# Optimization experiments

Measured on AMD Instinct MI355X. Metric: run time of the kernel, lower is better.

## Reference

```python
import math
import jax, jax.numpy as jnp
from jax import lax


D_MODEL = 1024
BATCH = 4
SEQ = 8192
DEPTH = 2

A_HEADS = 4
A_HEAD_DIM = 64
A_V_DIM = 2 * A_HEAD_DIM
A_WIDTH = A_HEADS * A_V_DIM
A_COLS = 3 * A_WIDTH
R_HEAD = 64
R_WIDTH = D_MODEL - A_WIDTH
R_HEADS = R_WIDTH // R_HEAD
N_DIR = 2
DECAY_LORA = 64
ICL_LORA = 64
GATE_LORA = 128
R_COLS = 3 * R_WIDTH + N_DIR * (DECAY_LORA + ICL_LORA) + GATE_LORA
R_SPLITS = (R_WIDTH, 2 * R_WIDTH, 3 * R_WIDTH,
            3 * R_WIDTH + N_DIR * DECAY_LORA,
            3 * R_WIDTH + N_DIR * (DECAY_LORA + ICL_LORA))
IN_COLS = A_COLS + R_COLS
D_FF = 4 * D_MODEL
ROPE_THETA = 10000.0
Q_BLOCK = 128
NORM_EPS = 1e-6
SUBLN_EPS = 1e-5
GN_EPS = 64e-5
N_MOD = 6


def rmsnorm(x, g, eps=NORM_EPS):
    x32 = x.astype(jnp.float32)
    y = x32 * lax.rsqrt(jnp.mean(x32 * x32, axis=-1, keepdims=True) + eps)
    return (y * g.astype(jnp.float32)).astype(x.dtype)


def rope_tables(seq, dim):
    inv = 1.0 / (ROPE_THETA ** (jnp.arange(0, dim, 2, dtype=jnp.float32) / dim))
    ang = jnp.arange(seq, dtype=jnp.float32)[:, None] * inv[None, :]
    return jnp.cos(ang), jnp.sin(ang)


def apply_rope(t, cos, sin):
    t32 = t.astype(jnp.float32)
    half = t.shape[-1] // 2
    t1, t2 = t32[..., :half], t32[..., half:]
    c = cos[None, :, None, None, :]
    s = sin[None, :, None, None, :]
    return jnp.concatenate([t1 * c - t2 * s, t1 * s + t2 * c], axis=-1).astype(t.dtype)


def diff_attention(zq, zk, zv, lam_q1, lam_k1, lam_q2, lam_k2, subln_w, lam_init):
    f32 = jnp.float32
    B, S, _ = zq.shape
    q = zq.reshape(B, S, A_HEADS, 2, A_HEAD_DIM)
    k = zk.reshape(B, S, A_HEADS, 2, A_HEAD_DIM)
    v = zv.reshape(B, S, A_HEADS, A_V_DIM)
    cos, sin = rope_tables(S, A_HEAD_DIM)
    q = apply_rope(q, cos, sin)
    k = apply_rope(k, cos, sin)
    lam = (jnp.exp(jnp.sum(lam_q1.astype(f32) * lam_k1.astype(f32)))
           - jnp.exp(jnp.sum(lam_q2.astype(f32) * lam_k2.astype(f32))) + lam_init)
    n_blocks = S // Q_BLOCK
    qb = q.reshape(B, n_blocks, Q_BLOCK, A_HEADS, 2, A_HEAD_DIM).swapaxes(0, 1)
    scale = A_HEAD_DIM ** -0.5

    def block(q_blk):
        s = jnp.einsum('bqhcd,bkhcd->bhcqk', q_blk, k).astype(f32) * scale
        p = jax.nn.softmax(s, axis=-1)
        w = p[:, :, 0] - lam * p[:, :, 1]
        return jnp.einsum('bhqk,bkhe->bqhe', w.astype(v.dtype), v)

    o = lax.map(block, qb)
    o = o.swapaxes(0, 1).reshape(B, S, A_HEADS, A_V_DIM).astype(f32)
    o = o * lax.rsqrt(jnp.mean(o * o, axis=-1, keepdims=True) + SUBLN_EPS)
    o = o * subln_w.astype(f32) * (1.0 - lam_init)
    return o.reshape(B, S, A_WIDTH).astype(zq.dtype)


def centred_shift_mix(z, mu):
    zp = jnp.pad(z, ((0, 0), (1, 1), (0, 0)))
    nb = 0.5 * (zp[:, :-2] + zp[:, 2:])
    return z + mu.astype(z.dtype) * (nb - z)


def rwkv7_step(state, inp):
    r_t, w_t, k_t, v_t, kk_t, a_t = inp
    sa = jnp.einsum('dbhvk,dbhk->dbhv', state, kk_t)
    state = (state * w_t[..., None, :]
             - sa[..., :, None] * (kk_t * a_t)[..., None, :]
             + v_t[..., :, None] * k_t[..., None, :])
    y = jnp.einsum('dbhvk,dbhk->dbhv', state, r_t)
    return state, y


def rwkv7_bidirectional(z, mu, w0, w2, a0, a2, g2, k_k, k_a, r_k, lnx_w, lnx_b):
    f32 = jnp.float32
    B, S, _ = z.shape
    z = centred_shift_mix(z, mu)
    r, k, v, zd, za, zg = jnp.split(z.astype(f32), R_SPLITS, axis=-1)
    zd = zd.reshape(B, S, N_DIR, DECAY_LORA)
    za = za.reshape(B, S, N_DIR, ICL_LORA)
    wl = w0.astype(f32) + jnp.einsum('bsdr,drc->bsdc', jnp.tanh(zd), w2.astype(f32))
    wl = -jax.nn.softplus(-wl) - 0.5
    decay = jnp.exp(-jnp.exp(wl))
    a = jax.nn.sigmoid(a0.astype(f32) + jnp.einsum('bsdr,drc->bsdc', za, a2.astype(f32)))
    g = jnp.einsum('bsr,rc->bsc', jax.nn.sigmoid(zg), g2.astype(f32))
    heads = lambda t: t.reshape(t.shape[:-1] + (R_HEADS, R_HEAD))
    kk = heads(k * k_k.astype(f32))
    kk = kk / jnp.maximum(jnp.sqrt(jnp.sum(kk * kk, axis=-1, keepdims=True)), 1e-12)
    kd = k[:, :, None, :] * (1.0 + (a - 1.0) * k_a.astype(f32))
    rh, vh = heads(r), heads(v)
    decay_h, a_h, kd_h = heads(decay), heads(a), heads(kd)

    def dir_shared(t):
        return jnp.stack([t, jnp.flip(t, 1)], 0).transpose(2, 0, 1, 3, 4)

    def dir_own(t):
        return jnp.stack([t[:, :, 0], jnp.flip(t[:, :, 1], 1)], 0).transpose(2, 0, 1, 3, 4)

    xs = (dir_shared(rh), dir_own(decay_h), dir_own(kd_h),
          dir_shared(vh), dir_shared(kk), dir_own(a_h))
    state0 = jnp.zeros((N_DIR, B, R_HEADS, R_HEAD, R_HEAD), f32)
    _, ys = lax.scan(rwkv7_step, state0, xs)
    y = (ys[:, 0] + jnp.flip(ys[:, 1], 0)).transpose(1, 0, 2, 3)
    mean = jnp.mean(y, axis=-1, keepdims=True)
    var = jnp.mean(jnp.square(y - mean), axis=-1, keepdims=True)
    y = ((y - mean) * lax.rsqrt(var + GN_EPS)).reshape(B, S, R_WIDTH)
    y = y * lnx_w.astype(f32) + lnx_b.astype(f32)
    bonus = jnp.sum(rh[:, :, None] * kd_h * r_k.astype(f32), axis=-1, keepdims=True) * vh[:, :, None]
    y = y + jnp.sum(bonus, axis=2).reshape(B, S, R_WIDTH)
    return (y * g).astype(z.dtype)


def setup_inputs(seed: int = 0) -> dict:
    key = jax.random.key(seed)
    ks = iter(jax.random.split(key, 32))
    L, D, f32 = DEPTH, D_MODEL, jnp.float32

    def nrm(shape, scale):
        return jax.random.normal(next(ks), shape, f32) * scale

    x = nrm((BATCH, SEQ, D), 1.0)
    c = nrm((BATCH, D), 1.0)
    w_ada = nrm((L, D, N_MOD * D), 0.5 * D ** -0.5)
    b_ada = nrm((L, N_MOD * D), 0.02)
    norm1 = 1.0 + nrm((L, D), 0.02)
    norm2 = 1.0 + nrm((L, D), 0.02)
    w_in = nrm((L, D, IN_COLS), D ** -0.5)
    w_out = nrm((L, D, D), D ** -0.5)
    lam_q1 = nrm((L, A_HEAD_DIM), 0.1)
    lam_k1 = nrm((L, A_HEAD_DIM), 0.1)
    lam_q2 = nrm((L, A_HEAD_DIM), 0.1)
    lam_k2 = nrm((L, A_HEAD_DIM), 0.1)
    subln_w = 1.0 + nrm((L, A_V_DIM), 0.02)
    tshift_mu = jax.random.uniform(next(ks), (L, R_COLS), f32)
    ramp = (jnp.arange(R_WIDTH, dtype=f32) / (R_WIDTH - 1)) ** 0.9
    decay_w0 = (-6.0 + 5.0 * ramp + 0.5)[None, None, :] + nrm((L, N_DIR, R_WIDTH), 0.3)
    decay_w2 = nrm((L, N_DIR, DECAY_LORA, R_WIDTH), 0.5 * DECAY_LORA ** -0.5)
    icl_a0 = nrm((L, N_DIR, R_WIDTH), 0.3)
    icl_a2 = nrm((L, N_DIR, ICL_LORA, R_WIDTH), ICL_LORA ** -0.5)
    gate_g2 = nrm((L, GATE_LORA, R_WIDTH), GATE_LORA ** -0.5)
    k_k = 0.85 + nrm((L, R_WIDTH), 0.05)
    k_a = 1.0 + nrm((L, R_WIDTH), 0.05)
    r_k = nrm((L, R_HEADS, R_HEAD), 0.1)
    lnx_w = 1.0 + nrm((L, R_WIDTH), 0.02)
    lnx_b = nrm((L, R_WIDTH), 0.02)
    w_up = nrm((L, D, D_FF), D ** -0.5)
    w_down = nrm((L, D_FF, D), D_FF ** -0.5)
    norm_f = 1.0 + nrm((D,), 0.02)
    return {'x': x, 'c': c, 'w_ada': w_ada, 'b_ada': b_ada, 'norm1': norm1, 'norm2': norm2,
            'w_in': w_in, 'w_out': w_out, 'lam_q1': lam_q1, 'lam_k1': lam_k1,
            'lam_q2': lam_q2, 'lam_k2': lam_k2, 'subln_w': subln_w, 'tshift_mu': tshift_mu,
            'decay_w0': decay_w0, 'decay_w2': decay_w2, 'icl_a0': icl_a0, 'icl_a2': icl_a2,
            'gate_g2': gate_g2, 'k_k': k_k, 'k_a': k_a, 'r_k': r_k, 'lnx_w': lnx_w,
            'lnx_b': lnx_b, 'w_up': w_up, 'w_down': w_down, 'norm_f': norm_f}


def reference(x, c, w_ada, b_ada, norm1, norm2, w_in, w_out, lam_q1, lam_k1, lam_q2, lam_k2,
              subln_w, tshift_mu, decay_w0, decay_w2, icl_a0, icl_a2, gate_g2, k_k, k_a, r_k,
              lnx_w, lnx_b, w_up, w_down, norm_f):
    for l in range(DEPTH):
        lam_init = 0.8 - 0.6 * math.exp(-0.3 * l)
        mod = jax.nn.silu(c) @ w_ada[l] + b_ada[l]
        sh1, sc1, gt1, sh2, sc2, gt2 = [m[:, None, :] for m in jnp.split(mod, N_MOD, axis=-1)]
        h = rmsnorm(x, norm1[l]) * (1.0 + sc1) + sh1
        proj = jnp.einsum('bsd,dc->bsc', h, w_in[l])
        zq = proj[..., :A_WIDTH]
        zk = proj[..., A_WIDTH:2 * A_WIDTH]
        zv = proj[..., 2 * A_WIDTH:A_COLS]
        zr = proj[..., A_COLS:]
        att = diff_attention(zq, zk, zv, lam_q1[l], lam_k1[l], lam_q2[l], lam_k2[l],
                             subln_w[l], lam_init)
        rec = rwkv7_bidirectional(zr, tshift_mu[l], decay_w0[l], decay_w2[l], icl_a0[l],
                                  icl_a2[l], gate_g2[l], k_k[l], k_a[l], r_k[l],
                                  lnx_w[l], lnx_b[l])
        mix = jnp.einsum('bsd,de->bse', jnp.concatenate([att, rec], axis=-1), w_out[l])
        x = x + gt1 * mix
        h = rmsnorm(x, norm2[l]) * (1.0 + sc2) + sh2
        u = jnp.square(jax.nn.relu(jnp.einsum('bsd,df->bsf', h, w_up[l])))
        x = x + gt2 * jnp.einsum('bsf,fd->bsd', u, w_down[l])
    return rmsnorm(x, norm_f)
```

## Files before the change

kernel.hip:

```cpp
#include <hip/hip_runtime.h>
#include <hip/hip_bf16.h>
#include <hip/hip_cooperative_groups.h>
#include <cstdio>
#include <cmath>
namespace cg = cooperative_groups;

#define DEVI __device__ __forceinline__
using bf16 = __hip_bfloat16;
typedef short bf16x8 __attribute__((ext_vector_type(8)));
typedef short s16x4 __attribute__((ext_vector_type(4)));
typedef float f32x16 __attribute__((ext_vector_type(16)));
typedef float f32x4 __attribute__((ext_vector_type(4)));
typedef unsigned u32x4 __attribute__((ext_vector_type(4)));
typedef unsigned u32x2 __attribute__((ext_vector_type(2)));
typedef float f32x2 __attribute__((ext_vector_type(2)));

constexpr int NTOK = 32768, SEQ = 8192, DM = 1024, LDP = 3456, DFF = 4096;
constexpr int NTHR = 512;
constexpr size_t MiB = 1024 * 1024;
constexpr size_t OFF_WT_IN = 0;
constexpr size_t OFF_WT_OUT = OFF_WT_IN + (size_t)3456 * 1024 * 2;
constexpr size_t OFF_WT_UP = OFF_WT_OUT + (size_t)1024 * 1024 * 2;
constexpr size_t OFF_WT_DOWN = OFF_WT_UP + (size_t)4096 * 1024 * 2;
constexpr size_t OFF_W2T = OFF_WT_DOWN + (size_t)4096 * 1024 * 2;
// ... 132 lines not shown
    else if ((t -= 1024) < 1024) { src = p.w_down + (size_t)l * 4096 * 1024; dst = (bf16*)(wsb + OFF_WT_DOWN); K = 4096; N = 1024; }
    else if ((t -= 1024) < 16) { const int d = t >> 3; t &= 7; src = p.decay_w2 + (size_t)(l * 2 + d) * 64 * 512; dst = (bf16*)(wsb + OFF_W2T) + d * 512 * 64; K = 64; N = 512; }
    else if ((t -= 16) < 16) { const int d = t >> 3; t &= 7; src = p.icl_a2 + (size_t)(l * 2 + d) * 64 * 512; dst = (bf16*)(wsb + OFF_A2T) + d * 512 * 64; K = 64; N = 512; }
    else { t -= 16; src = p.gate_g2 + (size_t)l * 128 * 512; dst = (bf16*)(wsb + OFF_G2T); K = 128; N = 512; }
    const int nt = N / 64; const int kt = t / nt, ntile = t % nt;
    conv_tile(src, N, dst, K, kt * 64, ntile * 64, tile);
  }
}

DEVI void phase_norm(const float* __restrict__ xin, const float* __restrict__ g, const float* __restrict__ modl, int shoff, int scoff,
                     bf16* __restrict__ H) {
  const int tid = tid_opaque(), w = tid >> 6, lane = tid & 63;
  for (int row = blockIdx.x * 8 + w; row < NTOK; row += gridDim.x * 8) {
    const int b = row >> 13; f32x4 v[4]; float ss = 0;
#pragma unroll
    for (int j = 0; j < 4; ++j) { v[j] = *(const f32x4*)&xin[(size_t)row * DM + j * 256 + lane * 4]; ss += v[j][0] * v[j][0] + v[j][1] * v[j][1] + v[j][2] * v[j][2] + v[j][3] * v[j][3]; }
    ss = red64(ss);
    const float rstd = rsqrtf(ss * (1.f / 1024.f) + 1e-6f);
#pragma unroll
    for (int j = 0; j < 4; ++j) {
      const int col = j * 256 + lane * 4;
      const f32x4 g4 = *(const f32x4*)&g[col];
      const f32x4 sc4 = *(const f32x4*)&modl[b * 6144 + scoff + col];
      const f32x4 sh4 = *(const f32x4*)&modl[b * 6144 + shoff + col];
      float o[4];
#pragma unroll
      for (int e = 0; e < 4; ++e) o[e] = v[j][e] * rstd * g4[e] * (1.f + sc4[e]) + sh4[e];
      u32x2 pk = {cvtpk(o[0], o[1]), cvtpk(o[2], o[3])};
      *(u32x2*)&H[(size_t)row * DM + col] = pk;
    }
  }
}
DEVI void phase_final_norm(float* __restrict__ x, const float* __restrict__ g) {
  const int tid = tid_opaque(), w = tid >> 6, lane = tid & 63;
  for (int row = blockIdx.x * 8 + w; row < NTOK; row += gridDim.x * 8) {
    f32x4 v[4]; float ss = 0;
#pragma unroll
    for (int j = 0; j < 4; ++j) { v[j] = *(const f32x4*)&x[(size_t)row * DM + j * 256 + lane * 4]; ss += v[j][0] * v[j][0] + v[j][1] * v[j][1] + v[j][2] * v[j][2] + v[j][3] * v[j][3]; }
    ss = red64(ss);
    const float rstd = rsqrtf(ss * (1.f / 1024.f) + 1e-6f);
#pragma unroll
    for (int j = 0; j < 4; ++j) {
      const int col = j * 256 + lane * 4;
      const f32x4 g4 = *(const f32x4*)&g[col];
      f32x4 o = {v[j][0] * rstd * g4[0], v[j][1] * rstd * g4[1], v[j][2] * rstd * g4[2], v[j][3] * rstd * g4[3]};
#ifdef SANITIZE
      for (int e = 0; e < 4; ++e) if (!(fabsf(o[e]) < 1e30f)) o[e] = 0.f;
#endif
      *(f32x4*)&x[(size_t)row * DM + col] = o;
    }
  }
}

template <class Epi>
DEVI void gemm_tile(const bf16* __restrict__ A, int lda, const bf16* __restrict__ Bt, int ldb, int K, int m0, int n0, char* lds, Epi&& epi) {
  const int tid = tid_opaque(), wid = tid >> 6, lane = tid & 63, r32 = lane & 31, hi = lane >> 5;
  const int wm = wid >> 1, wn = wid & 1;
  char* As = lds; char* Bs = lds + 65536;
  f32x16 acc00 = {}, acc01 = {}, acc02 = {}, acc03 = {}, acc10 = {}, acc11 = {}, acc12 = {}, acc13 = {};
  const int lrow = tid >> 3, lch = tid & 7, gch = lch ^ ((lrow >> 1) & 7);
  const bf16* Ag = A + (size_t)(m0 + lrow) * lda + gch * 8;
  const bf16* Bg = Bt + (size_t)(n0 + lrow) * ldb + gch * 8;
#define GLDS(buf, k0) do { char* a_ = As + (buf) * 32768 + wid * 1024; char* b_ = Bs + (buf) * 32768 + wid * 1024; \
    _Pragma("unroll") for (int i_ = 0; i_ < 4; ++i_) { \
      __builtin_amdgcn_global_load_lds((const GAS unsigned*)(Ag + (size_t)(64 * i_) * lda + (k0)), (LAS unsigned*)(a_ + i_ * 8192), 16, 0, 0); \
      __builtin_amdgcn_global_load_lds((const GAS unsigned*)(Bg + (size_t)(64 * i_) * ldb + (k0)), (LAS unsigned*)(b_ + i_ * 8192), 16, 0, 0); } } while (0)
  const int KT = K >> 6;
  const int arow0 = wm * 64 + r32, arow1 = arow0 + 32, brow0 = wn * 128 + r32;
  const int asw = (arow0 >> 1) & 7;
  const int bsw = (brow0 >> 1) & 7;
  GLDS(0, 0); asm volatile("s_waitcnt vmcnt(0)" ::: "memory"); __syncthreads();
#pragma unroll 2
  for (int kt = 0; kt < KT; ++kt) {
    if (kt + 1 < KT) GLDS((kt + 1) & 1, (kt + 1) * 64);
    const char* Ab = As + (kt & 1) * 32768; const char* Bb = Bs + (kt & 1) * 32768;
#define FRAGS(KK, A0, A1, B0, B1, B2, B3) do { const int ch_ = (KK) * 2 + hi; \
      A0 = *(const bf16x8*)(Ab + arow0 * 128 + ((ch_ ^ asw) * 16)); A1 = *(const bf16x8*)(Ab + arow1 * 128 + ((ch_ ^ asw) * 16)); \
      B0 = *(const bf16x8*)(Bb + brow0 * 128 + ((ch_ ^ bsw) * 16)); B1 = *(const bf16x8*)(Bb + (brow0 + 32) * 128 + ((ch_ ^ bsw) * 16)); \
      B2 = *(const bf16x8*)(Bb + (brow0 + 64) * 128 + ((ch_ ^ bsw) * 16)); B3 = *(const bf16x8*)(Bb + (brow0 + 96) * 128 + ((ch_ ^ bsw) * 16)); } while (0)
#define MMAS(A0, A1, B0, B1, B2, B3) do { \
      acc00 = __builtin_amdgcn_mfma_f32_32x32x16_bf16(B0, A0, acc00, 0, 0, 0); acc01 = __builtin_amdgcn_mfma_f32_32x32x16_bf16(B1, A0, acc01, 0, 0, 0); \
      acc02 = __builtin_amdgcn_mfma_f32_32x32x16_bf16(B2, A0, acc02, 0, 0, 0); acc03 = __builtin_amdgcn_mfma_f32_32x32x16_bf16(B3, A0, acc03, 0, 0, 0); \
      acc10 = __builtin_amdgcn_mfma_f32_32x32x16_bf16(B0, A1, acc10, 0, 0, 0); acc11 = __builtin_amdgcn_mfma_f32_32x32x16_bf16(B1, A1, acc11, 0, 0, 0); \
      acc12 = __builtin_amdgcn_mfma_f32_32x32x16_bf16(B2, A1, acc12, 0, 0, 0); acc13 = __builtin_amdgcn_mfma_f32_32x32x16_bf16(B3, A1, acc13, 0, 0, 0); } while (0)
    {
      bf16x8 xa0, xa1, xb0, xb1, xb2, xb3, ya0, ya1, yb0, yb1, yb2, yb3;
      FRAGS(0, xa0, xa1, xb0, xb1, xb2, xb3);
      FRAGS(1, ya0, ya1, yb0, yb1, yb2, yb3); SBAR();
      MMAS(xa0, xa1, xb0, xb1, xb2, xb3); SBAR();
      FRAGS(2, xa0, xa1, xb0, xb1, xb2, xb3); SBAR();
      MMAS(ya0, ya1, yb0, yb1, yb2, yb3); SBAR();
      FRAGS(3, ya0, ya1, yb0, yb1, yb2, yb3); SBAR();
      MMAS(xa0, xa1, xb0, xb1, xb2, xb3); SBAR();
      MMAS(ya0, ya1, yb0, yb1, yb2, yb3);
    }
#undef FRAGS
#undef MMAS
    asm volatile("s_waitcnt vmcnt(0)" ::: "memory");
    __syncthreads();
  }
#undef GLDS
  const int mw = m0 + wm * 64 + r32, nw = n0 + wn * 128;
  epi(acc00, acc01, acc02, acc03, mw, nw, hi);
  epi(acc10, acc11, acc12, acc13, mw + 32, nw, hi);
}
DEVI u32x2 pk4(float a, float b, float c, float d) { u32x2 r = {cvtpk(a, b), cvtpk(c, d)}; return r; }

constexpr float ATT_SCALE = 0.125f;
constexpr float ATT_THR = 8.f;
constexpr int SHM_V = 64 * 128 * 2, SHM_K = 64 * 128 * 2;
#define KSWZ(row, colB) ((row) * 256 + ((colB) ^ (((row) & 7) << 4)))
DEVI void partialSM(f32x16& p0, f32x16& p1, float& m_reg, float& mn, float& alpha) {
  constexpr float C = ATT_SCALE * 1.4426950408889634f;
  float pmax = p0[0];
#pragma unroll
  for (int r = 1; r < 16; ++r) pmax = fmaxf(pmax, p0[r]);
#pragma unroll
  for (int r = 0; r < 16; ++r) pmax = fmaxf(pmax, p1[r]);
  { auto rr = __builtin_amdgcn_permlane32_swap(__float_as_uint(pmax), __float_as_uint(pmax), false, false);
    pmax = fmaxf(__uint_as_float(rr[0]), __uint_as_float(rr[1])); }
  if (__builtin_expect(__all(pmax - m_reg <= ATT_THR / ATT_SCALE), 1)) { mn = m_reg; alpha = 1.f; }
  else { mn = fmaxf(m_reg, pmax); alpha = __builtin_amdgcn_exp2f((m_reg - mn) * C); m_reg = mn; }
  const float mnC = -mn * C;
#pragma unroll
  for (int r = 0; r < 16; ++r) p0[r] = __builtin_amdgcn_exp2f(fmaf(p0[r], C, mnC));
#pragma unroll
  for (int r = 0; r < 16; ++r) p1[r] = __builtin_amdgcn_exp2f(fmaf(p1[r], C, mnC));
}
DEVI void finishSM(f32x16& p0, f32x16& p1, float alpha, float& l_reg, bf16x8& pa0, bf16x8& pa1, bf16x8& pa2, bf16x8& pa3) {
  float ps = 0;
#pragma unroll
  for (int r = 0; r < 16; ++r) ps += p0[r];
#pragma unroll
  for (int r = 0; r < 16; ++r) ps += p1[r];
  { auto rr = __builtin_amdgcn_permlane32_swap(__float_as_uint(ps), __float_as_uint(ps), false, false);
    ps = __uint_as_float(rr[0]) + __uint_as_float(rr[1]); }
  l_reg = l_reg * alpha + ps;
#define PK4(P, BASE, OUT) do { unsigned a0 = cvtpk(P[BASE + 0], P[BASE + 1]), a1 = cvtpk(P[BASE + 2], P[BASE + 3]);   \
    unsigned b0 = cvtpk(P[BASE + 4], P[BASE + 5]), b1 = cvtpk(P[BASE + 6], P[BASE + 7]);                              \
    auto r0 = __builtin_amdgcn_permlane32_swap(a0, b0, false, false); auto r1 = __builtin_amdgcn_permlane32_swap(a1, b1, false, false); \
    u32x4 w = {r0[0], r1[0], r0[1], r1[1]}; OUT = *reinterpret_cast<bf16x8*>(&w); } while (0)
  PK4(p0, 0, pa0); PK4(p0, 8, pa1); PK4(p1, 0, pa2); PK4(p1, 8, pa3);
#undef PK4
}
DEVI int v_st(int k, int c) { const int kk = (k & ~0xC) | ((k & 4) << 1) | ((k & 8) >> 1); return ((kk >> 3) * 4 + (c >> 5)) * 512 + ((kk & 7) * 32 + (c & 31)) * 2; }
DEVI int v_rd_base(int lane) { return ((lane & 3) << 3) | (((lane >> 2) & 3) << 6) | (((lane >> 4) & 1) << 5) | (((lane >> 5) & 1) << 8); }
constexpr int v_rd_off(int d0, int ks, int half) { return d0 * 512 + ks * 4096 + half * 2048; }
template <int OFF> DEVI s16x4 tr_read(int vb) {
  s16x4 r; asm volatile("ds_read_b64_tr_b16 %0, %1 offset:%2" : "=&v"(r) : "v"(vb), "i"(OFF) : "memory"); return r;
}
template <int D0> DEVI void pv_one(f32x16& od, int vb, bf16x8 pa0, bf16x8 pa1, bf16x8 pa2, bf16x8 pa3) {
  const s16x4 l0 = tr_read<v_rd_off(D0, 0, 0)>(vb), h0 = tr_read<v_rd_off(D0, 0, 1)>(vb), l1 = tr_read<v_rd_off(D0, 1, 0)>(vb), h1 = tr_read<v_rd_off(D0, 1, 1)>(vb);
  const s16x4 l2 = tr_read<v_rd_off(D0, 2, 0)>(vb), h2 = tr_read<v_rd_off(D0, 2, 1)>(vb), l3 = tr_read<v_rd_off(D0, 3, 0)>(vb), h3 = tr_read<v_rd_off(D0, 3, 1)>(vb);
  asm volatile("s_waitcnt lgkmcnt(0)" ::: "memory"); SBAR();
#define PK(L, H) (bf16x8){L[0], L[1], L[2], L[3], H[0], H[1], H[2], H[3]}
  od = __builtin_amdgcn_mfma_f32_32x32x16_bf16(pa0, PK(l0, h0), od, 0, 0, 0);
  od = __builtin_amdgcn_mfma_f32_32x32x16_bf16(pa1, PK(l1, h1), od, 0, 0, 0);
  od = __builtin_amdgcn_mfma_f32_32x32x16_bf16(pa2, PK(l2, h2), od, 0, 0, 0);
// ... 345 lines not shown
DEVI bool tile_map(int round, int bid, int nb, int nM, int nN, int SM, int SN, int& mt, int& nt) {
  if (nb == 256) {
    const int xcd = bid & 7, j = bid >> 3, nsn = nN / SN, st = round * 8 + xcd;
    if (st >= (nM / SM) * nsn) return false;
    mt = (st / nsn) * SM + j / SN; nt = (st % nsn) * SN + j % SN; return true;
  }
  const int it = round * nb + bid; if (it >= nM * nN) return false;
  mt = it / nN; nt = it % nN; return true;
}

#define WT_IN ((bf16*)(WSV(p) + OFF_WT_IN))
#define WT_OUT ((bf16*)(WSV(p) + OFF_WT_OUT))
#define WT_UP ((bf16*)(WSV(p) + OFF_WT_UP))
#define WT_DOWN ((bf16*)(WSV(p) + OFF_WT_DOWN))
#define W2T ((bf16*)(WSV(p) + OFF_W2T))
#define A2T ((bf16*)(WSV(p) + OFF_A2T))
#define G2T ((bf16*)(WSV(p) + OFF_G2T))
#define PJ ((bf16*)(WSV(p) + OFF_U))
#define U PJ
#define ZL ((bf16*)(WSV(p) + OFF_ZL))
#define H ((bf16*)(WSV(p) + OFF_H))
#define OMW ((_Float16*)(WSV(p) + OFF_OMW))
#define AA ((bf16*)(WSV(p) + OFF_A))
#define GG ((bf16*)(WSV(p) + OFF_G))
#define MODP ((const float*)(WSV(p) + OFF_MOD))
#define cosT ((const float*)(WSV(p) + OFF_COS))
#define sinT ((const float*)(WSV(p) + OFF_SIN))
__global__ void __launch_bounds__(NTHR) fwd_megakernel(Params p) {
  extern __shared__ __attribute__((aligned(16))) char lds[];
  cg::grid_group grid = cg::this_grid();
  const int nb = gridDim.x, bid = blockIdx.x;
  unsigned* gbar = (unsigned*)(p.ws + OFF_BAR); unsigned gtarget = 0;
  grid.sync();
  phase_mod(p, lds);
  phase_rope(p);
  phase_conv(p, 0, lds);
  GSYNC();

  for (int l = 0; l < 2; ++l) {
    const float* xin = (l == 0) ? p.x : p.out;
    const float* modl = launder(MODP + (size_t)l * 4 * 6144);
    if (l > 0) phase_conv(p, l, lds);
    phase_norm(xin, p.norm1 + l * DM, modl, 0, 1024, H);
#ifdef REP_EW
    phase_norm(xin, p.norm1 + l * DM, modl, 0, 1024, H);
#endif
    GSYNC();
#ifdef REP_G1
    for (int rep = 0; rep < 2; ++rep)
#endif
    for (int rnd = 0;; ++rnd) {
      int mt, nt; if (!tile_map(rnd, bid, nb, 128, 14, 16, 2, mt, nt)) break;
      gemm_tile(H, DM, WT_IN, DM, DM, mt * 256, nt * 256, lds,
        [&](f32x16& c0, f32x16& c1, f32x16& c2, f32x16& c3, int m, int nw, int hi) {
          if (nw >= LDP) return;
          bf16* dst = PJ + (size_t)m * LDP + nw + 4 * hi;
          if (nw < 1024) {
            const int pos = m & (SEQ - 1);
            const float* ct = cosT + pos * 32 + 4 * hi; const float* st = sinT + pos * 32 + 4 * hi;
#pragma unroll
            for (int g = 0; g < 4; ++g) {
              const f32x4 cs = *(const f32x4*)(ct + 8 * g), sn = *(const f32x4*)(st + 8 * g);
              *(u32x2*)(dst + 8 * g) = pk4(c0[4 * g] * cs[0] - c1[4 * g] * sn[0], c0[4 * g + 1] * cs[1] - c1[4 * g + 1] * sn[1],
                                           c0[4 * g + 2] * cs[2] - c1[4 * g + 2] * sn[2], c0[4 * g + 3] * cs[3] - c1[4 * g + 3] * sn[3]);
              *(u32x2*)(dst + 32 + 8 * g) = pk4(c0[4 * g] * sn[0] + c1[4 * g] * cs[0], c0[4 * g + 1] * sn[1] + c1[4 * g + 1] * cs[1],
                                                c0[4 * g + 2] * sn[2] + c1[4 * g + 2] * cs[2], c0[4 * g + 3] * sn[3] + c1[4 * g + 3] * cs[3]);
              *(u32x2*)(dst + 64 + 8 * g) = pk4(c2[4 * g] * cs[0] - c3[4 * g] * sn[0], c2[4 * g + 1] * cs[1] - c3[4 * g + 1] * sn[1],
                                                c2[4 * g + 2] * cs[2] - c3[4 * g + 2] * sn[2], c2[4 * g + 3] * cs[3] - c3[4 * g + 3] * sn[3]);
              *(u32x2*)(dst + 96 + 8 * g) = pk4(c2[4 * g] * sn[0] + c3[4 * g] * cs[0], c2[4 * g + 1] * sn[1] + c3[4 * g + 1] * cs[1],
                                                c2[4 * g + 2] * sn[2] + c3[4 * g + 2] * cs[2], c2[4 * g + 3] * sn[3] + c3[4 * g + 3] * cs[3]);
            }
          } else {
#pragma unroll
            for (int g = 0; g < 4; ++g) {
              *(u32x2*)(dst + 8 * g) = pk4(c0[4 * g], c0[4 * g + 1], c0[4 * g + 2], c0[4 * g + 3]);
              *(u32x2*)(dst + 32 + 8 * g) = pk4(c1[4 * g], c1[4 * g + 1], c1[4 * g + 2], c1[4 * g + 3]);
              *(u32x2*)(dst + 64 + 8 * g) = pk4(c2[4 * g], c2[4 * g + 1], c2[4 * g + 2], c2[4 * g + 3]);
              *(u32x2*)(dst + 96 + 8 * g) = pk4(c3[4 * g], c3[4 * g + 1], c3[4 * g + 2], c3[4 * g + 3]);
            }
          }
        });
    }
    GSYNC();
    phase_zl(p, l);
#ifdef REP_EW
    phase_zl(p, l);
#endif
    {
      float s1 = 0, s2 = 0;
      for (int i = 0; i < 64; ++i) { s1 += p.lam_q1[l * 64 + i] * p.lam_k1[l * 64 + i]; s2 += p.lam_q2[l * 64 + i] * p.lam_k2[l * 64 + i]; }
      const float lam_init = 0.8f - 0.6f * expf(-0.3f * (float)l);
      const float lam = expf(s1) - expf(s2) + lam_init;
#ifndef SKIP_ATT
#ifdef REP_ATT
      for (int rep = 0; rep < 2; ++rep) {
      const bool dst_ = rep == 1;
#else
      { const bool dst_ = true;
#endif
      if (nb == 256) {
        const int xcd = bid & 7, jj = bid >> 3;
#pragma unroll 1
        for (int i4 = 0; i4 < 4; ++i4) {
          {
            const int bh = xcd + 8 * (i4 >> 1), qb = jj + 32 * (i4 & 1);
            attn_item(PJ, bh >> 2, bh & 3, qb, lam, 1.f - lam_init, p.subln_w + l * 128, lds, dst_);
          }
        }
      } else {
#pragma unroll 1
        for (int it = bid; it < 1024; it += nb) attn_item(PJ, it >> 8, (it >> 6) & 3, it & 63, lam, 1.f - lam_init, p.subln_w + l * 128, lds, dst_);
      }
      }
#endif
    }
    GSYNC();
#ifdef REP_LORA
    for (int rep = 0; rep < 2; ++rep)
#endif
    for (int it = bid; it < 5 * 256; it += nb) {
      const int g = it / 256, t = it % 256, mt = t >> 1, nt = t & 1, d = g & 1;
      const bf16* Ap; const bf16* Bp; int ldb, KK;
      if (g < 2) { Ap = ZL + d * 64; Bp = W2T + d * 512 * 64; ldb = 64; KK = 64; }
      else if (g < 4) { Ap = ZL + 128 + d * 64; Bp = A2T + d * 512 * 64; ldb = 64; KK = 64; }
      else { Ap = ZL + 256; Bp = G2T; ldb = 128; KK = 128; }
      const float* w0 = p.decay_w0 + (size_t)(l * 2 + d) * 512; const float* a0 = p.icl_a0 + (size_t)(l * 2 + d) * 512;
      gemm_tile(Ap, 384, Bp, ldb, KK, mt * 256, nt * 256, lds,
        [&](f32x16& c0, f32x16& c1, f32x16& c2, f32x16& c3, int m, int nw, int hi) {
          auto tile_ = [&](const f32x16& c, const int j) {
#pragma unroll
            for (int gq = 0; gq < 4; ++gq) {
              const int col = nw + 32 * j + 8 * gq + 4 * hi;
              float o[4];
              if (g < 2) {
                const f32x4 w0c = *(const f32x4*)&w0[col];
#pragma unroll
                for (int e = 0; e < 4; ++e) {
                  const float nx = -(c[4 * gq + e] + w0c[e]);
                  const float sp = fmaxf(nx, 0.f) + __logf(1.f + __expf(-fabsf(nx)));
                  const float ee = __expf(-sp - 0.5f);
                  o[e] = ee < 0.03125f ? ee * (1.f - ee * (0.5f - ee * (1.f / 6.f - ee * (1.f / 24.f)))) : 1.f - __expf(-ee);
                }
                typedef _Float16 h4 __attribute__((ext_vector_type(4)));
                h4 hv = {(_Float16)o[0], (_Float16)o[1], (_Float16)o[2], (_Float16)o[3]};
                *(h4*)&OMW[((size_t)m * 2 + d) * 512 + col] = hv;
              } else if (g < 4) {
                const f32x4 a0c = *(const f32x4*)&a0[col];
#pragma unroll
                for (int e = 0; e < 4; ++e) o[e] = 1.f / (1.f + __expf(-(c[4 * gq + e] + a0c[e])));
                *(u32x2*)&AA[((size_t)m * 2 + d) * 512 + col] = pk4(o[0], o[1], o[2], o[3]);
              } else {
                *(u32x2*)&GG[(size_t)m * 512 + col] = pk4(c[4 * gq], c[4 * gq + 1], c[4 * gq + 2], c[4 * gq + 3]);
              }
            }
                    };
          tile_(c0, 0); tile_(c1, 1); tile_(c2, 2); tile_(c3, 3);

        });
    }
    GSYNC();
    phase_mix(p, l);
#ifdef REP_EW
    phase_mix(p, l);
#endif
    GSYNC();
#ifndef SKIP_SCAN
#ifdef REP_SCAN
    phase_scan<REP_SCAN>(p, l, lds);
#endif
    phase_scan<0>(p, l, lds);
#endif
    GSYNC();
#ifndef SKIP_POST
    phase_post(p, l);
#endif
    GSYNC();
    for (int rnd = 0;; ++rnd) {
      int mt, nt; if (!tile_map(rnd, bid, nb, 128, 4, 8, 4, mt, nt)) break;
      gemm_tile(PJ, LDP, WT_OUT, DM, DM, mt * 256, nt * 256, lds,
        [&](f32x16& c0, f32x16& c1, f32x16& c2, f32x16& c3, int m, int nw, int hi) {
          const int b = m >> 13; const float* gt = modl + b * 6144 + 2048 + nw + 4 * hi;
          const float* xi = xin + (size_t)m * DM + nw + 4 * hi; float* xo = p.out + (size_t)m * DM + nw + 4 * hi;
          auto tile_ = [&](const f32x16& c, const int j) {
#pragma unroll
            for (int g = 0; g < 4; ++g) {
              const f32x4 x4 = *(const f32x4*)(xi + 32 * j + 8 * g), g4 = *(const f32x4*)(gt + 32 * j + 8 * g);
              f32x4 o = {x4[0] + g4[0] * c[4 * g], x4[1] + g4[1] * c[4 * g + 1], x4[2] + g4[2] * c[4 * g + 2], x4[3] + g4[3] * c[4 * g + 3]};
              *(f32x4*)(xo + 32 * j + 8 * g) = o;
            }
                    };
          tile_(c0, 0); tile_(c1, 1); tile_(c2, 2); tile_(c3, 3);

        });
    }
    GSYNC();
    phase_norm(p.out, p.norm2 + l * DM, modl, 3072, 4096, H);
#ifdef REP_EW
    phase_norm(p.out, p.norm2 + l * DM, modl, 3072, 4096, H);
#endif
    GSYNC();
#ifdef REP_UP
    for (int rep = 0; rep < 2; ++rep)
#endif
    for (int rnd = 0;; ++rnd) {
      int mt, nt; if (!tile_map(rnd, bid, nb, 128, 16, 4, 8, mt, nt)) break;
      gemm_tile(H, DM, WT_UP, DM, DM, mt * 256, nt * 256, lds,
        [&](f32x16& c0, f32x16& c1, f32x16& c2, f32x16& c3, int m, int nw, int hi) {
          bf16* dst = U + (size_t)m * DFF + nw + 4 * hi;
          auto tile_ = [&](const f32x16& c, const int j) {
#pragma unroll
            for (int g = 0; g < 4; ++g) {
              const float u0 = fmaxf(c[4 * g], 0.f), u1 = fmaxf(c[4 * g + 1], 0.f), u2 = fmaxf(c[4 * g + 2], 0.f), u3 = fmaxf(c[4 * g + 3], 0.f);
              *(u32x2*)(dst + 32 * j + 8 * g) = pk4(u0 * u0, u1 * u1, u2 * u2, u3 * u3);
            }
                    };
          tile_(c0, 0); tile_(c1, 1); tile_(c2, 2); tile_(c3, 3);

        });
    }
    GSYNC();
    for (int rnd = 0;; ++rnd) {
      int mt, nt; if (!tile_map(rnd, bid, nb, 128, 4, 8, 4, mt, nt)) break;
      gemm_tile(U, DFF, WT_DOWN, DFF, DFF, mt * 256, nt * 256, lds,
        [&](f32x16& c0, f32x16& c1, f32x16& c2, f32x16& c3, int m, int nw, int hi) {
          const int b = m >> 13; const float* gt = modl + b * 6144 + 5120 + nw + 4 * hi;
          float* xo = p.out + (size_t)m * DM + nw + 4 * hi;
          auto tile_ = [&](const f32x16& c, const int j) {
#pragma unroll
            for (int g = 0; g < 4; ++g) {
              const f32x4 x4 = *(const f32x4*)(xo + 32 * j + 8 * g), g4 = *(const f32x4*)(gt + 32 * j + 8 * g);
              f32x4 o = {x4[0] + g4[0] * c[4 * g], x4[1] + g4[1] * c[4 * g + 1], x4[2] + g4[2] * c[4 * g + 2], x4[3] + g4[3] * c[4 * g + 3]};
              *(f32x4*)(xo + 32 * j + 8 * g) = o;
            }
                    };
          tile_(c0, 0); tile_(c1, 1); tile_(c2, 2); tile_(c3, 3);

        });
    }
    GSYNC();
  }
#ifdef REP_BAR
  for (int i = 0; i < 20; ++i) GSYNC();
#endif
  phase_final_norm(p.out, p.norm_f);
}

extern "C" void kernel_launch(void* const* d_in, const int* in_sizes, int n_in, void* d_out, int out_size, void* d_ws, size_t ws_size,
                              hipStream_t stream) {
  static int grid_blocks = 0;
  if (n_in != 27 || ws_size < WS_NEED) { fprintf(stderr, "kernel_launch: bad n_in %d or ws_size %zu (< %zu)\n", n_in, ws_size, (size_t)WS_NEED); return; }
  if (!grid_blocks) {
    int dev = 0, cus = 0, per_cu = 0;
    hipGetDevice(&dev);
    hipDeviceGetAttribute(&cus, hipDeviceAttributeMultiprocessorCount, dev);
    hipFuncSetAttribute((const void*)fwd_megakernel, hipFuncAttributeMaxDynamicSharedMemorySize, LDS_BYTES);
    hipOccupancyMaxActiveBlocksPerMultiprocessor(&per_cu, fwd_megakernel, NTHR, LDS_BYTES);
    if (per_cu < 1) per_cu = 1;
    if (per_cu > 1) per_cu = 1;
    grid_blocks = cus * per_cu;
  }
  Params p{};
  const float** pp = (const float**)&p;
  for (int i = 0; i < 27; ++i) pp[i] = (const float*)d_in[i];
  p.out = (float*)d_out; p.ws = (char*)d_ws;
  for (int i = 0; i < 32; ++i) p.inv_freq[i] = 1.0f / powf(10000.0f, (float)(2 * i) / 64.0f);
  hipMemsetAsync((char*)d_ws + OFF_BAR, 0, 256, stream);
  void* args[] = {&p};
  hipError_t e = hipLaunchCooperativeKernel((void*)fwd_megakernel, dim3(grid_blocks), dim3(NTHR), args, LDS_BYTES, stream);
  if (e != hipSuccess) fprintf(stderr, "cooperative launch failed: %s (grid %d)\n", hipGetErrorString(e), grid_blocks);
}
```

Baseline: 7.684 ms.

## Switch GEMM tile from 32x32x16 to 16x16x32 MFMA fragments

The shared GEMM tile now uses 16x16x32 bf16 MFMA instructions with a 4x8 grid of 4-wide accumulators per wave instead of 32x32x16 with 2x4 16-wide accumulators. LDS fragment loads, the swizzle indexing and every GEMM epilogue (RoPE, plain store, LoRA activations, residual adds, relu-squared) are rewritten for the new output layout. The aim is a better MFMA issue rate and a different LDS read pattern. It also changes register usage and the epilogue store granularity. Pointers are laundered as well.

```diff
diff --git a/kernel.hip b/kernel.hip
--- a/kernel.hip
+++ b/kernel.hip
@@ -208,58 +208,60 @@
   }
 }
 
+typedef float f32x4v __attribute__((ext_vector_type(4)));
 template <class Epi>
 DEVI void gemm_tile(const bf16* __restrict__ A, int lda, const bf16* __restrict__ Bt, int ldb, int K, int m0, int n0, char* lds, Epi&& epi) {
-  const int tid = tid_opaque(), wid = tid >> 6, lane = tid & 63, r32 = lane & 31, hi = lane >> 5;
+  const int tid = tid_opaque(), wid = tid >> 6, lane = tid & 63, l15 = lane & 15, q = lane >> 4;
   const int wm = wid >> 1, wn = wid & 1;
   char* As = lds; char* Bs = lds + 65536;
-  f32x16 acc00 = {}, acc01 = {}, acc02 = {}, acc03 = {}, acc10 = {}, acc11 = {}, acc12 = {}, acc13 = {};
+  f32x4v acc[4][8];
+#pragma unroll
+  for (int i = 0; i < 4; ++i)
+#pragma unroll
+    for (int j = 0; j < 8; ++j) acc[i][j] = f32x4v{0.f, 0.f, 0.f, 0.f};
   const int lrow = tid >> 3, lch = tid & 7, gch = lch ^ ((lrow >> 1) & 7);
-  const bf16* Ag = A + (size_t)(m0 + lrow) * lda + gch * 8;
-  const bf16* Bg = Bt + (size_t)(n0 + lrow) * ldb + gch * 8;
+  const bf16* Ag = launder(A) + (size_t)(m0 + lrow) * lda + gch * 8;
+  const bf16* Bg = launder(Bt) + (size_t)(n0 + lrow) * ldb + gch * 8;
 #define GLDS(buf, k0) do { char* a_ = As + (buf) * 32768 + wid * 1024; char* b_ = Bs + (buf) * 32768 + wid * 1024; \
     _Pragma("unroll") for (int i_ = 0; i_ < 4; ++i_) { \
       __builtin_amdgcn_global_load_lds((const GAS unsigned*)(Ag + (size_t)(64 * i_) * lda + (k0)), (LAS unsigned*)(a_ + i_ * 8192), 16, 0, 0); \
       __builtin_amdgcn_global_load_lds((const GAS unsigned*)(Bg + (size_t)(64 * i_) * ldb + (k0)), (LAS unsigned*)(b_ + i_ * 8192), 16, 0, 0); } } while (0)
   const int KT = K >> 6;
-  const int arow0 = wm * 64 + r32, arow1 = arow0 + 32, brow0 = wn * 128 + r32;
-  const int asw = (arow0 >> 1) & 7;
-  const int bsw = (brow0 >> 1) & 7;
+  const int sw = (l15 >> 1) & 7;
+  const int aoff = (wm * 64 + l15) * 128, boff = (wn * 128 + l15) * 128;
   GLDS(0, 0); asm volatile("s_waitcnt vmcnt(0)" ::: "memory"); __syncthreads();
 #pragma unroll 2
   for (int kt = 0; kt < KT; ++kt) {
     if (kt + 1 < KT) GLDS((kt + 1) & 1, (kt + 1) * 64);
-    const char* Ab = As + (kt & 1) * 32768; const char* Bb = Bs + (kt & 1) * 32768;
-#define FRAGS(KK, A0, A1, B0, B1, B2, B3) do { const int ch_ = (KK) * 2 + hi; \
-      A0 = *(const bf16x8*)(Ab + arow0 * 128 + ((ch_ ^ asw) * 16)); A1 = *(const bf16x8*)(Ab + arow1 * 128 + ((ch_ ^ asw) * 16)); \
-      B0 = *(const bf16x8*)(Bb + brow0 * 128 + ((ch_ ^ bsw) * 16)); B1 = *(const bf16x8*)(Bb + (brow0 + 32) * 128 + ((ch_ ^ bsw) * 16)); \
-      B2 = *(const bf16x8*)(Bb + (brow0 + 64) * 128 + ((ch_ ^ bsw) * 16)); B3 = *(const bf16x8*)(Bb + (brow0 + 96) * 128 + ((ch_ ^ bsw) * 16)); } while (0)
-#define MMAS(A0, A1, B0, B1, B2, B3) do { \
-      acc00 = __builtin_amdgcn_mfma_f32_32x32x16_bf16(B0, A0, acc00, 0, 0, 0); acc01 = __builtin_amdgcn_mfma_f32_32x32x16_bf16(B1, A0, acc01, 0, 0, 0); \
-      acc02 = __builtin_amdgcn_mfma_f32_32x32x16_bf16(B2, A0, acc02, 0, 0, 0); acc03 = __builtin_amdgcn_mfma_f32_32x32x16_bf16(B3, A0, acc03, 0, 0, 0); \
-      acc10 = __builtin_amdgcn_mfma_f32_32x32x16_bf16(B0, A1, acc10, 0, 0, 0); acc11 = __builtin_amdgcn_mfma_f32_32x32x16_bf16(B1, A1, acc11, 0, 0, 0); \
-      acc12 = __builtin_amdgcn_mfma_f32_32x32x16_bf16(B2, A1, acc12, 0, 0, 0); acc13 = __builtin_amdgcn_mfma_f32_32x32x16_bf16(B3, A1, acc13, 0, 0, 0); } while (0)
-    {
-      bf16x8 xa0, xa1, xb0, xb1, xb2, xb3, ya0, ya1, yb0, yb1, yb2, yb3;
-      FRAGS(0, xa0, xa1, xb0, xb1, xb2, xb3);
-      FRAGS(1, ya0, ya1, yb0, yb1, yb2, yb3); SBAR();
-      MMAS(xa0, xa1, xb0, xb1, xb2, xb3); SBAR();
-      FRAGS(2, xa0, xa1, xb0, xb1, xb2, xb3); SBAR();
-      MMAS(ya0, ya1, yb0, yb1, yb2, yb3); SBAR();
-      FRAGS(3, ya0, ya1, yb0, yb1, yb2, yb3); SBAR();
-      MMAS(xa0, xa1, xb0, xb1, xb2, xb3); SBAR();
-      MMAS(ya0, ya1, yb0, yb1, yb2, yb3);
-    }
-#undef FRAGS
-#undef MMAS
+    const char* Ab = As + (kt & 1) * 32768 + aoff; const char* Bb = Bs + (kt & 1) * 32768 + boff;
+#pragma unroll
+    for (int s2 = 0; s2 < 2; ++s2) {
+      const int ch = ((4 * s2 + q) ^ sw) * 16;
+      bf16x8 af[4];
+#pragma unroll
+      for (int i = 0; i < 4; ++i) af[i] = *(const bf16x8*)(Ab + i * 2048 + ch);
+#pragma unroll
+      for (int jh = 0; jh < 2; ++jh) {
+        bf16x8 bfr[4];
+#pragma unroll
+        for (int j = 0; j < 4; ++j) bfr[j] = *(const bf16x8*)(Bb + (jh * 4 + j) * 2048 + ch);
+#pragma unroll
+        for (int i = 0; i < 4; ++i)
+#pragma unroll
+          for (int j = 0; j < 4; ++j) acc[i][jh * 4 + j] = __builtin_amdgcn_mfma_f32_16x16x32_bf16(bfr[j], af[i], acc[i][jh * 4 + j], 0, 0, 0);
+        SBAR();
+      }
+    }
     asm volatile("s_waitcnt vmcnt(0)" ::: "memory");
     __syncthreads();
   }
 #undef GLDS
-  const int mw = m0 + wm * 64 + r32, nw = n0 + wn * 128;
-  epi(acc00, acc01, acc02, acc03, mw, nw, hi);
-  epi(acc10, acc11, acc12, acc13, mw + 32, nw, hi);
-}
+  const int mw = m0 + wm * 64 + l15, nw = n0 + wn * 128;
+#pragma unroll
+  for (int i = 0; i < 4; ++i) epi(acc[i][0], acc[i][1], acc[i][2], acc[i][3], acc[i][4], acc[i][5], acc[i][6], acc[i][7], mw + 16 * i, nw, q);
+}
+#define EPI_ARGS f32x4v c0, f32x4v c1, f32x4v c2, f32x4v c3, f32x4v c4, f32x4v c5, f32x4v c6, f32x4v c7, int m, int nw, int q
+#define EPI_TILES(F) do { F(c0, 0); F(c1, 1); F(c2, 2); F(c3, 3); F(c4, 4); F(c5, 5); F(c6, 6); F(c7, 7); } while (0)
 DEVI u32x2 pk4(float a, float b, float c, float d) { u32x2 r = {cvtpk(a, b), cvtpk(c, d)}; return r; }
 
 constexpr float ATT_SCALE = 0.125f;
@@ -711,32 +713,21 @@
     for (int rnd = 0;; ++rnd) {
       int mt, nt; if (!tile_map(rnd, bid, nb, 128, 14, 16, 2, mt, nt)) break;
       gemm_tile(H, DM, WT_IN, DM, DM, mt * 256, nt * 256, lds,
-        [&](f32x16& c0, f32x16& c1, f32x16& c2, f32x16& c3, int m, int nw, int hi) {
+        [&](EPI_ARGS) {
           if (nw >= LDP) return;
-          bf16* dst = PJ + (size_t)m * LDP + nw + 4 * hi;
+          bf16* dst = PJ + (size_t)m * LDP + nw + 4 * q;
           if (nw < 1024) {
             const int pos = m & (SEQ - 1);
-            const float* ct = cosT + pos * 32 + 4 * hi; const float* st = sinT + pos * 32 + 4 * hi;
-#pragma unroll
-            for (int g = 0; g < 4; ++g) {
-              const f32x4 cs = *(const f32x4*)(ct + 8 * g), sn = *(const f32x4*)(st + 8 * g);
-              *(u32x2*)(dst + 8 * g) = pk4(c0[4 * g] * cs[0] - c1[4 * g] * sn[0], c0[4 * g + 1] * cs[1] - c1[4 * g + 1] * sn[1],
-                                           c0[4 * g + 2] * cs[2] - c1[4 * g + 2] * sn[2], c0[4 * g + 3] * cs[3] - c1[4 * g + 3] * sn[3]);
-              *(u32x2*)(dst + 32 + 8 * g) = pk4(c0[4 * g] * sn[0] + c1[4 * g] * cs[0], c0[4 * g + 1] * sn[1] + c1[4 * g + 1] * cs[1],
-                                                c0[4 * g + 2] * sn[2] + c1[4 * g + 2] * cs[2], c0[4 * g + 3] * sn[3] + c1[4 * g + 3] * cs[3]);
-              *(u32x2*)(dst + 64 + 8 * g) = pk4(c2[4 * g] * cs[0] - c3[4 * g] * sn[0], c2[4 * g + 1] * cs[1] - c3[4 * g + 1] * sn[1],
-                                                c2[4 * g + 2] * cs[2] - c3[4 * g + 2] * sn[2], c2[4 * g + 3] * cs[3] - c3[4 * g + 3] * sn[3]);
-              *(u32x2*)(dst + 96 + 8 * g) = pk4(c2[4 * g] * sn[0] + c3[4 * g] * cs[0], c2[4 * g + 1] * sn[1] + c3[4 * g + 1] * cs[1],
-                                                c2[4 * g + 2] * sn[2] + c3[4 * g + 2] * cs[2], c2[4 * g + 3] * sn[3] + c3[4 * g + 3] * cs[3]);
-            }
+            const float* ct = cosT + pos * 32 + 4 * q; const float* st = sinT + pos * 32 + 4 * q;
+#define ROPE(T1, T2, IDX, OFF) do { const f32x4 cs = *(const f32x4*)(ct + (IDX)), sn = *(const f32x4*)(st + (IDX)); \
+              *(u32x2*)(dst + (OFF)) = pk4(T1[0] * cs[0] - T2[0] * sn[0], T1[1] * cs[1] - T2[1] * sn[1], T1[2] * cs[2] - T2[2] * sn[2], T1[3] * cs[3] - T2[3] * sn[3]); \
+              *(u32x2*)(dst + (OFF) + 32) = pk4(T1[0] * sn[0] + T2[0] * cs[0], T1[1] * sn[1] + T2[1] * cs[1], T1[2] * sn[2] + T2[2] * cs[2], T1[3] * sn[3] + T2[3] * cs[3]); } while (0)
+            ROPE(c0, c2, 0, 0); ROPE(c1, c3, 16, 16); ROPE(c4, c6, 0, 64); ROPE(c5, c7, 16, 80);
+#undef ROPE
           } else {
-#pragma unroll
-            for (int g = 0; g < 4; ++g) {
-              *(u32x2*)(dst + 8 * g) = pk4(c0[4 * g], c0[4 * g + 1], c0[4 * g + 2], c0[4 * g + 3]);
-              *(u32x2*)(dst + 32 + 8 * g) = pk4(c1[4 * g], c1[4 * g + 1], c1[4 * g + 2], c1[4 * g + 3]);
-              *(u32x2*)(dst + 64 + 8 * g) = pk4(c2[4 * g], c2[4 * g + 1], c2[4 * g + 2], c2[4 * g + 3]);
-              *(u32x2*)(dst + 96 + 8 * g) = pk4(c3[4 * g], c3[4 * g + 1], c3[4 * g + 2], c3[4 * g + 3]);
-            }
+#define PLAIN(C, J) *(u32x2*)(dst + 16 * (J)) = pk4(C[0], C[1], C[2], C[3])
+            EPI_TILES(PLAIN);
+#undef PLAIN
           }
         });
     }
@@ -785,36 +776,32 @@
       else { Ap = ZL + 256; Bp = G2T; ldb = 128; KK = 128; }
       const float* w0 = p.decay_w0 + (size_t)(l * 2 + d) * 512; const float* a0 = p.icl_a0 + (size_t)(l * 2 + d) * 512;
       gemm_tile(Ap, 384, Bp, ldb, KK, mt * 256, nt * 256, lds,
-        [&](f32x16& c0, f32x16& c1, f32x16& c2, f32x16& c3, int m, int nw, int hi) {
-          auto tile_ = [&](const f32x16& c, const int j) {
-#pragma unroll
-            for (int gq = 0; gq < 4; ++gq) {
-              const int col = nw + 32 * j + 8 * gq + 4 * hi;
-              float o[4];
-              if (g < 2) {
-                const f32x4 w0c = *(const f32x4*)&w0[col];
-#pragma unroll
-                for (int e = 0; e < 4; ++e) {
-                  const float nx = -(c[4 * gq + e] + w0c[e]);
-                  const float sp = fmaxf(nx, 0.f) + __logf(1.f + __expf(-fabsf(nx)));
-                  const float ee = __expf(-sp - 0.5f);
-                  o[e] = ee < 0.03125f ? ee * (1.f - ee * (0.5f - ee * (1.f / 6.f - ee * (1.f / 24.f)))) : 1.f - __expf(-ee);
-                }
-                typedef _Float16 h4 __attribute__((ext_vector_type(4)));
-                h4 hv = {(_Float16)o[0], (_Float16)o[1], (_Float16)o[2], (_Float16)o[3]};
-                *(h4*)&OMW[((size_t)m * 2 + d) * 512 + col] = hv;
-              } else if (g < 4) {
-                const f32x4 a0c = *(const f32x4*)&a0[col];
-#pragma unroll
-                for (int e = 0; e < 4; ++e) o[e] = 1.f / (1.f + __expf(-(c[4 * gq + e] + a0c[e])));
-                *(u32x2*)&AA[((size_t)m * 2 + d) * 512 + col] = pk4(o[0], o[1], o[2], o[3]);
-              } else {
-                *(u32x2*)&GG[(size_t)m * 512 + col] = pk4(c[4 * gq], c[4 * gq + 1], c[4 * gq + 2], c[4 * gq + 3]);
+        [&](EPI_ARGS) {
+          auto tile_ = [&](const f32x4v c, const int j) {
+            const int col = nw + 16 * j + 4 * q;
+            float o[4];
+            if (g < 2) {
+              const f32x4 w0c = *(const f32x4*)&w0[col];
+#pragma unroll
+              for (int e = 0; e < 4; ++e) {
+                const float nx = -(c[e] + w0c[e]);
+                const float sp = fmaxf(nx, 0.f) + __logf(1.f + __expf(-fabsf(nx)));
+                const float ee = __expf(-sp - 0.5f);
+                o[e] = ee < 0.03125f ? ee * (1.f - ee * (0.5f - ee * (1.f / 6.f - ee * (1.f / 24.f)))) : 1.f - __expf(-ee);
               }
+              typedef _Float16 h4 __attribute__((ext_vector_type(4)));
+              h4 hv = {(_Float16)o[0], (_Float16)o[1], (_Float16)o[2], (_Float16)o[3]};
+              *(h4*)&OMW[((size_t)m * 2 + d) * 512 + col] = hv;
+            } else if (g < 4) {
+              const f32x4 a0c = *(const f32x4*)&a0[col];
+#pragma unroll
+              for (int e = 0; e < 4; ++e) o[e] = 1.f / (1.f + __expf(-(c[e] + a0c[e])));
+              *(u32x2*)&AA[((size_t)m * 2 + d) * 512 + col] = pk4(o[0], o[1], o[2], o[3]);
+            } else {
+              *(u32x2*)&GG[(size_t)m * 512 + col] = pk4(c[0], c[1], c[2], c[3]);
             }
-                    };
-          tile_(c0, 0); tile_(c1, 1); tile_(c2, 2); tile_(c3, 3);
-
+          };
+          EPI_TILES(tile_);
         });
     }
     GSYNC();
@@ -837,19 +824,15 @@
     for (int rnd = 0;; ++rnd) {
       int mt, nt; if (!tile_map(rnd, bid, nb, 128, 4, 8, 4, mt, nt)) break;
       gemm_tile(PJ, LDP, WT_OUT, DM, DM, mt * 256, nt * 256, lds,
-        [&](f32x16& c0, f32x16& c1, f32x16& c2, f32x16& c3, int m, int nw, int hi) {
-          const int b = m >> 13; const float* gt = modl + b * 6144 + 2048 + nw + 4 * hi;
-          const float* xi = xin + (size_t)m * DM + nw + 4 * hi; float* xo = p.out + (size_t)m * DM + nw + 4 * hi;
-          auto tile_ = [&](const f32x16& c, const int j) {
-#pragma unroll
-            for (int g = 0; g < 4; ++g) {
-              const f32x4 x4 = *(const f32x4*)(xi + 32 * j + 8 * g), g4 = *(const f32x4*)(gt + 32 * j + 8 * g);
-              f32x4 o = {x4[0] + g4[0] * c[4 * g], x4[1] + g4[1] * c[4 * g + 1], x4[2] + g4[2] * c[4 * g + 2], x4[3] + g4[3] * c[4 * g + 3]};
-              *(f32x4*)(xo + 32 * j + 8 * g) = o;
-            }
-                    };
-          tile_(c0, 0); tile_(c1, 1); tile_(c2, 2); tile_(c3, 3);
-
+        [&](EPI_ARGS) {
+          const int b = m >> 13; const float* gt = modl + b * 6144 + 2048 + nw + 4 * q;
+          const float* xi = xin + (size_t)m * DM + nw + 4 * q; float* xo = p.out + (size_t)m * DM + nw + 4 * q;
+          auto tile_ = [&](const f32x4v c, const int j) {
+            const f32x4 x4 = *(const f32x4*)(xi + 16 * j), g4 = *(const f32x4*)(gt + 16 * j);
+            f32x4 o = {x4[0] + g4[0] * c[0], x4[1] + g4[1] * c[1], x4[2] + g4[2] * c[2], x4[3] + g4[3] * c[3]};
+            *(f32x4*)(xo + 16 * j) = o;
+          };
+          EPI_TILES(tile_);
         });
     }
     GSYNC();
@@ -864,36 +847,28 @@
     for (int rnd = 0;; ++rnd) {
       int mt, nt; if (!tile_map(rnd, bid, nb, 128, 16, 4, 8, mt, nt)) break;
       gemm_tile(H, DM, WT_UP, DM, DM, mt * 256, nt * 256, lds,
-        [&](f32x16& c0, f32x16& c1, f32x16& c2, f32x16& c3, int m, int nw, int hi) {
-          bf16* dst = U + (size_t)m * DFF + nw + 4 * hi;
-          auto tile_ = [&](const f32x16& c, const int j) {
-#pragma unroll
-            for (int g = 0; g < 4; ++g) {
-              const float u0 = fmaxf(c[4 * g], 0.f), u1 = fmaxf(c[4 * g + 1], 0.f), u2 = fmaxf(c[4 * g + 2], 0.f), u3 = fmaxf(c[4 * g + 3], 0.f);
-              *(u32x2*)(dst + 32 * j + 8 * g) = pk4(u0 * u0, u1 * u1, u2 * u2, u3 * u3);
-            }
-                    };
-          tile_(c0, 0); tile_(c1, 1); tile_(c2, 2); tile_(c3, 3);
-
+        [&](EPI_ARGS) {
+          bf16* dst = U + (size_t)m * DFF + nw + 4 * q;
+          auto tile_ = [&](const f32x4v c, const int j) {
+            const float u0 = fmaxf(c[0], 0.f), u1 = fmaxf(c[1], 0.f), u2 = fmaxf(c[2], 0.f), u3 = fmaxf(c[3], 0.f);
+            *(u32x2*)(dst + 16 * j) = pk4(u0 * u0, u1 * u1, u2 * u2, u3 * u3);
+          };
+          EPI_TILES(tile_);
         });
     }
     GSYNC();
     for (int rnd = 0;; ++rnd) {
       int mt, nt; if (!tile_map(rnd, bid, nb, 128, 4, 8, 4, mt, nt)) break;
       gemm_tile(U, DFF, WT_DOWN, DFF, DFF, mt * 256, nt * 256, lds,
-        [&](f32x16& c0, f32x16& c1, f32x16& c2, f32x16& c3, int m, int nw, int hi) {
-          const int b = m >> 13; const float* gt = modl + b * 6144 + 5120 + nw + 4 * hi;
-          float* xo = p.out + (size_t)m * DM + nw + 4 * hi;
-          auto tile_ = [&](const f32x16& c, const int j) {
-#pragma unroll
-            for (int g = 0; g < 4; ++g) {
-              const f32x4 x4 = *(const f32x4*)(xo + 32 * j + 8 * g), g4 = *(const f32x4*)(gt + 32 * j + 8 * g);
-              f32x4 o = {x4[0] + g4[0] * c[4 * g], x4[1] + g4[1] * c[4 * g + 1], x4[2] + g4[2] * c[4 * g + 2], x4[3] + g4[3] * c[4 * g + 3]};
-              *(f32x4*)(xo + 32 * j + 8 * g) = o;
-            }
-                    };
-          tile_(c0, 0); tile_(c1, 1); tile_(c2, 2); tile_(c3, 3);
-
+        [&](EPI_ARGS) {
+          const int b = m >> 13; const float* gt = modl + b * 6144 + 5120 + nw + 4 * q;
+          float* xo = p.out + (size_t)m * DM + nw + 4 * q;
+          auto tile_ = [&](const f32x4v c, const int j) {
+            const f32x4 x4 = *(const f32x4*)(xo + 16 * j), g4 = *(const f32x4*)(gt + 16 * j);
+            f32x4 o = {x4[0] + g4[0] * c[0], x4[1] + g4[1] * c[1], x4[2] + g4[2] * c[2], x4[3] + g4[3] * c[3]};
+            *(f32x4*)(xo + 16 * j) = o;
+          };
+          EPI_TILES(tile_);
         });
     }
     GSYNC();
```

Result: faster. 7.434 ms, median of 2 (-3.2%).
